# Kernel optimization log

Hardware: AMD Instinct MI355X
Metric: run time of the kernel (lower is better)

## Reference

```python
import jax, jax.numpy as jnp
from jax import lax
import numpy as np

D_MODEL = 1024
BATCH = 32
SEQ = 2048
DEPTH = 2
DEC_BATCH = 4
DEC_SEQ = 4096

GRID_W = 64
ATTN_HEADS = 8
ATTN_HEAD_DIM = 64
ATTN_WIDTH = ATTN_HEADS * ATTN_HEAD_DIM
WIN_ROWS = 8
WIN_COLS = 16
QBLK_COLS = 16
KBLK_COLS = QBLK_COLS + WIN_COLS
N_CBLK = GRID_W // QBLK_COLS
SSM_HEADS = 8
SSM_HEAD_DIM = 64
SSM_WIDTH = SSM_HEADS * SSM_HEAD_DIM
SSM_GROUPS = 2
SSM_STATE = 128
CONV_W = 5
CONV_DIM = SSM_WIDTH + 2 * SSM_GROUPS * SSM_STATE
CHUNK = 128
D_MIX = ATTN_WIDTH + SSM_WIDTH
D_IN_PROJ = 3 * ATTN_WIDTH + SSM_WIDTH + CONV_DIM + 2 * SSM_HEADS
SPLITS = [ATTN_WIDTH, 2 * ATTN_WIDTH, 3 * ATTN_WIDTH, 3 * ATTN_WIDTH + SSM_WIDTH,
          3 * ATTN_WIDTH + SSM_WIDTH + CONV_DIM]
D_FF = 2816
ALPHA = (2 * DEPTH) ** 0.25
BETA = (8 * DEPTH) ** -0.25
LN_EPS = 1e-5
RMS_EPS = 1e-6


def layer_norm(x, g, b):
    x32 = x.astype(jnp.float32)
    mu = jnp.mean(x32, axis=-1, keepdims=True)
    xc = x32 - mu
    var = jnp.mean(xc * xc, axis=-1, keepdims=True)
    y = xc * lax.rsqrt(var + LN_EPS) * g.astype(jnp.float32) + b.astype(jnp.float32)
    return y.astype(x.dtype)


def rms_norm(x, g):
    x32 = x.astype(jnp.float32)
    y = x32 * lax.rsqrt(jnp.mean(x32 * x32, axis=-1, keepdims=True) + RMS_EPS)
    return y * g.astype(jnp.float32)


def swiglu_ffn(x, w_gate, w_up, w_down):
    return (jax.nn.silu(x @ w_gate) * (x @ w_up)) @ w_down


def neighbourhood_attention(q, k, v, rpb):
    bsz, t, h, dh = q.shape
    rows = t // GRID_W
    kr = min(WIN_ROWS, rows)
    qcol = np.arange(GRID_W).reshape(N_CBLK, QBLK_COLS)
    kstart = np.clip(np.arange(N_CBLK) * QBLK_COLS - WIN_COLS // 2, 0, GRID_W - KBLK_COLS)
    kcol = kstart[:, None] + np.arange(KBLK_COLS)
    cstart = np.clip(qcol - WIN_COLS // 2, 0, GRID_W - WIN_COLS)
    col_valid = (kcol[:, None, :] >= cstart[:, :, None]) & (kcol[:, None, :] < cstart[:, :, None] + WIN_COLS)
    col_off = np.clip(kcol[:, None, :] - qcol[:, :, None] + WIN_COLS - 1, 0, 2 * WIN_COLS - 2)
    rpb_cols = jnp.where(col_valid, rpb[:, :, col_off].astype(jnp.float32), -jnp.inf)

    qg = q.reshape(bsz, rows, N_CBLK, QBLK_COLS, h, dh)
    kg_cols = k.reshape(bsz, rows, GRID_W, h, dh)[:, :, kcol]
    vg_cols = v.reshape(bsz, rows, GRID_W, h, dh)[:, :, kcol]

    def row_block(r):
        rs = jnp.clip(r - kr // 2, 0, rows - kr)
        k_blk = lax.dynamic_slice_in_dim(kg_cols, rs, kr, axis=1)
        v_blk = lax.dynamic_slice_in_dim(vg_cols, rs, kr, axis=1)
        q_blk = lax.dynamic_index_in_dim(qg, r, axis=1, keepdims=False)
        row_off = rs + jnp.arange(kr) - r + (WIN_ROWS - 1)
        bias = jnp.take(rpb_cols, row_off, axis=1).transpose(0, 2, 3, 1, 4)
        s = jnp.einsum('bjqhd,brjkhd->bhjqrk', q_blk, k_blk).astype(jnp.float32) + bias[None]
        p = jax.nn.softmax(s.reshape(s.shape[:4] + (kr * KBLK_COLS,)), axis=-1).reshape(s.shape)
        o = jnp.einsum('bhjqrk,brjkhd->bjqhd', p.astype(v.dtype), v_blk)
        return o.reshape(bsz, GRID_W, h, dh)

    out = lax.map(row_block, jnp.arange(rows))
    return jnp.moveaxis(out, 0, 1).reshape(bsz, t, h * dh)


def ssd_chunked(x, dt, a, b_mat, c_mat):
    bsz, t, h, p = x.shape
    g, n = b_mat.shape[2], b_mat.shape[3]
    e = h // g
    nc = t // CHUNK
    xd = (x.astype(jnp.float32) * dt[..., None]).reshape(bsz, nc, CHUNK, g, e, p)
    la = (dt * a).reshape(bsz, nc, CHUNK, g, e).transpose(0, 3, 4, 1, 2)
    a_cum = jnp.cumsum(la, axis=-1)
    bc = b_mat.astype(jnp.float32).reshape(bsz, nc, CHUNK, g, n)
    cc = c_mat.astype(jnp.float32).reshape(bsz, nc, CHUNK, g, n)
    cb = jnp.einsum('bclgn,bcsgn->bgcls', cc, bc)
    seg = a_cum[..., :, None] - a_cum[..., None, :]
    causal = np.tril(np.ones((CHUNK, CHUNK), dtype=bool))
    decay = jnp.exp(jnp.where(causal, seg, -jnp.inf))
    y_diag = jnp.einsum('bgcls,bgecls,bcsgep->bclgep', cb, decay, xd)
    decay_states = jnp.exp(a_cum[..., -1:] - a_cum)
    states = jnp.einsum('bclgn,bgecl,bclgep->bcgepn', bc, decay_states, xd)
    chunk_decay = jnp.exp(a_cum[..., -1])

    def step(hstate, inp):
        st, dec = inp
        return hstate * dec[..., None, None] + st, hstate

    _, prev = lax.scan(step, jnp.zeros_like(states[:, 0]),
                       (jnp.moveaxis(states, 1, 0), jnp.moveaxis(chunk_decay, 3, 0)))
    prev = jnp.moveaxis(prev, 0, 1)
    y_off = jnp.einsum('bclgn,bcgepn,bgecl->bclgep', cc, prev, jnp.exp(a_cum))
    return (y_diag + y_off).reshape(bsz, t, h, p)


def dwconv_centred(u, w, b):
    c = u.shape[-1]
    out = lax.conv_general_dilated(u, w[:, None, :].astype(u.dtype), window_strides=(1,),
                                   padding=[(CONV_W // 2, CONV_W // 2)],
                                   dimension_numbers=('NWC', 'WIO', 'NWC'), feature_group_count=c)
    return out + b


def ssd_mixer(z, xbc, dt_raw, conv_w, conv_b, dt_bias, a_log, d_skip, norm_g):
    bsz, t = z.shape[:2]
    xbc = jax.nn.silu(dwconv_centred(xbc, conv_w, conv_b))
    xs = xbc[..., :SSM_WIDTH].reshape(bsz, t, SSM_HEADS, SSM_HEAD_DIM)
    bm = xbc[..., SSM_WIDTH:SSM_WIDTH + SSM_GROUPS * SSM_STATE].reshape(bsz, t, SSM_GROUPS, SSM_STATE)
    cm = xbc[..., SSM_WIDTH + SSM_GROUPS * SSM_STATE:].reshape(bsz, t, SSM_GROUPS, SSM_STATE)
    dt = jax.nn.softplus(dt_raw.astype(jnp.float32).reshape(bsz, t, 2, SSM_HEADS) + dt_bias.astype(jnp.float32))
    a = -jnp.exp(a_log.astype(jnp.float32))
    y_f = ssd_chunked(xs, dt[:, :, 0], a[0], bm, cm)
    y_b = ssd_chunked(xs[:, ::-1], dt[:, ::-1, 1], a[1], bm[:, ::-1], cm[:, ::-1])[:, ::-1]
    y = y_f + y_b + d_skip.astype(jnp.float32)[:, None] * xs.astype(jnp.float32)
    y = y.reshape(bsz, t, SSM_WIDTH)
    return rms_norm(y * jax.nn.silu(z.astype(jnp.float32)), norm_g).astype(z.dtype)


def hybrid_mixer(x, w_in, conv_w, conv_b, dt_bias, a_log, d_skip, ssm_norm_g, attn_norm_g, rpb, w_out):
    bsz, t, _ = x.shape
    proj = x @ w_in
    q, k, v, z, xbc, dt_raw = jnp.split(proj, SPLITS, axis=-1)
    q = q.reshape(bsz, t, ATTN_HEADS, ATTN_HEAD_DIM) * (ATTN_HEAD_DIM ** -0.5)
    k = k.reshape(bsz, t, ATTN_HEADS, ATTN_HEAD_DIM)
    v = v.reshape(bsz, t, ATTN_HEADS, ATTN_HEAD_DIM)
    attn = rms_norm(neighbourhood_attention(q, k, v, rpb), attn_norm_g).astype(x.dtype)
    ssm = ssd_mixer(z, xbc, dt_raw, conv_w, conv_b, dt_bias, a_log, d_skip, ssm_norm_g)
    return jnp.concatenate([attn, ssm], axis=-1) @ w_out


def setup_inputs(seed: int = 0) -> dict:
    key = jax.random.key(seed)
    ks = jax.random.split(key, 26)
    nrm = lambda k, shape, s: jax.random.normal(k, shape, jnp.float32) * s
    dt0 = jnp.exp(jax.random.uniform(ks[10], (DEPTH, 2, SSM_HEADS), jnp.float32,
                                     minval=float(np.log(1e-3)), maxval=float(np.log(1e-1))))
    return {
        "x_prompt": nrm(ks[0], (BATCH, SEQ, D_MODEL), 1.0),
        "x_sample": nrm(ks[1], (DEC_BATCH, DEC_SEQ, D_MODEL), 1.0),
        "ffn1_w_gate": nrm(ks[2], (DEPTH, D_MODEL, D_FF), D_MODEL ** -0.5),
        "ffn1_w_up": nrm(ks[3], (DEPTH, D_MODEL, D_FF), D_MODEL ** -0.5),
        "ffn1_w_down": nrm(ks[4], (DEPTH, D_FF, D_MODEL), BETA * D_FF ** -0.5),
        "ln1_g": 1.0 + nrm(ks[5], (DEPTH, D_MODEL), 0.02),
        "ln1_b": nrm(ks[6], (DEPTH, D_MODEL), 0.02),
        "w_in": nrm(ks[7], (DEPTH, D_MODEL, D_IN_PROJ), D_MODEL ** -0.5),
        "conv_w": nrm(ks[8], (DEPTH, CONV_W, CONV_DIM), CONV_W ** -0.5),
        "conv_b": nrm(ks[9], (DEPTH, CONV_DIM), 0.01),
        "dt_bias": dt0 + jnp.log(-jnp.expm1(-dt0)),
        "a_log": jnp.log(jax.random.uniform(ks[11], (DEPTH, 2, SSM_HEADS), jnp.float32, minval=1.0, maxval=16.0)),
        "d_skip": 1.0 + nrm(ks[12], (DEPTH, SSM_HEADS), 0.02),
        "ssm_norm_g": 1.0 + nrm(ks[13], (DEPTH, SSM_WIDTH), 0.02),
        "attn_norm_g": 1.0 + nrm(ks[14], (DEPTH, ATTN_WIDTH), 0.02),
        "rpb": nrm(ks[15], (DEPTH, ATTN_HEADS, 2 * WIN_ROWS - 1, 2 * WIN_COLS - 1), 0.1),
        "w_out": nrm(ks[16], (DEPTH, D_MIX, D_MODEL), BETA * D_MIX ** -0.5),
        "ln2_g": 1.0 + nrm(ks[17], (DEPTH, D_MODEL), 0.02),
        "ln2_b": nrm(ks[18], (DEPTH, D_MODEL), 0.02),
        "ffn2_w_gate": nrm(ks[19], (DEPTH, D_MODEL, D_FF), D_MODEL ** -0.5),
        "ffn2_w_up": nrm(ks[20], (DEPTH, D_MODEL, D_FF), D_MODEL ** -0.5),
        "ffn2_w_down": nrm(ks[21], (DEPTH, D_FF, D_MODEL), BETA * D_FF ** -0.5),
        "ln3_g": 1.0 + nrm(ks[22], (DEPTH, D_MODEL), 0.02),
        "ln3_b": nrm(ks[23], (DEPTH, D_MODEL), 0.02),
    }


def reference(x_prompt, x_sample, ffn1_w_gate, ffn1_w_up, ffn1_w_down, ln1_g, ln1_b, w_in, conv_w, conv_b,
              dt_bias, a_log, d_skip, ssm_norm_g, attn_norm_g, rpb, w_out, ln2_g, ln2_b,
              ffn2_w_gate, ffn2_w_up, ffn2_w_down, ln3_g, ln3_b):
    def trunk(x):
        for l in range(DEPTH):
            x = layer_norm(ALPHA * x + 0.5 * swiglu_ffn(x, ffn1_w_gate[l], ffn1_w_up[l], ffn1_w_down[l]),
                           ln1_g[l], ln1_b[l])
            mix = hybrid_mixer(x, w_in[l], conv_w[l], conv_b[l], dt_bias[l], a_log[l], d_skip[l],
                               ssm_norm_g[l], attn_norm_g[l], rpb[l], w_out[l])
            x = layer_norm(ALPHA * x + mix, ln2_g[l], ln2_b[l])
            x = layer_norm(ALPHA * x + 0.5 * swiglu_ffn(x, ffn2_w_gate[l], ffn2_w_up[l], ffn2_w_down[l]),
                           ln3_g[l], ln3_b[l])
        return x

    y_prompt = trunk(x_prompt)
    y_sample = trunk(x_sample)
    return (y_prompt, y_sample)
```

## Files before the change

kernel.hip:

```cpp
#include <hip/hip_runtime.h>
#include <hip/hip_cooperative_groups.h>
#include <cstdio>
#include <cstdint>
namespace cg = cooperative_groups;
namespace pg8 {
#define PG8_LAS __attribute__((address_space(3)))
typedef unsigned short bf16_t;
typedef short bf16x8 __attribute__((ext_vector_type(8)));
typedef float f32x4 __attribute__((ext_vector_type(4)));
typedef unsigned u32x4 __attribute__((ext_vector_type(4)));
constexpr int BM = 256, BK = 64, HALF = 128, HTB = HALF * BK * 2  , STAGE_BYTES = 8 * HTB, NXCD = 8, WGM = 8;

__host__ __device__ __forceinline__ int lds_byte(int r, int c) { const int st = (r >> 4) * 2 + (c >> 5), rr = r & 15, cc = c & 31, ob = rr * 64 + cc * 2; return st * 1024 + (ob ^ (((ob >> 9) & 1) << 5)); }
__host__ __device__ __forceinline__ void stage_rc(int b, int& R, int& C) { const int st = b / 1024, sb = b % 1024, swz = sb ^ (((sb >> 9) & 1) << 5); R = (st >> 1) * 16 + swz / 64; C = (st & 1) * 32 + (swz % 64) / 2; }
__host__ __device__ __forceinline__ int perm32(int rho) { const int n = rho >> 4, i = rho & 15; return 8 * (i >> 2) + 4 * n + (i & 3); }

struct Unit { int pm, pn; };
struct Gemm { const bf16_t* A; const bf16_t* Bt; int M, N, K; };

struct StaticOrder {
    int nM, nN, nwg, G, c;
    __host__ __device__ void init(int M, int N, int G_, int c_) { nM = M / BM; nN = N / BM; nwg = nM * nN; G = G_; c = c_; }
    __host__ __device__ bool next(int i, Unit& u) const {
        const long L = (long)i * G + c; if (L >= nwg) return false;
// ... 404 lines not shown
          for (int e = 0; e < 8; ++e) Lw[8192 + tok * 64 + 8 * part + e] = o[e];
          if (part == 0) { const float dtv = softplus_f(DT[(size_t)m * 16 + dir * 8 + h] + dtb); Lw[10240 + tok] = dtv; Lw[10272 + tok] = expf(dtv * a); }
        }
        __syncthreads();
        for (int i = 0; i < 32; ++i) {
            const int ti = dir == 0 ? i : 31 - i;
            const float d = Lw[10272 + ti], dtv = Lw[10240 + ti], xv = Lw[8192 + ti * 64 + p], xdt = xv * dtv;
            float y = 0.f;
#pragma unroll
            for (int k4 = 0; k4 < 8; ++k4) { const f32x4 bv = *(const LAS f32x4*)(Lw + ti * 128 + 32 * nq + 4 * k4), cv = *(const LAS f32x4*)(Lw + 4096 + ti * 128 + 32 * nq + 4 * k4);
#pragma unroll
                for (int e = 0; e < 4; ++e) { s[4 * k4 + e] = s[4 * k4 + e] * d + xdt * bv[e]; y += s[4 * k4 + e] * cv[e]; } }
            y += __shfl_xor(y, 16); y += __shfl_xor(y, 32);
            if (nq == 0) atomicAdd(Y + (size_t)(s0 + tbase + ti) * 512 + h * 64 + p, y + (dir == 0 ? dskip * xv : 0.f));
        }
    }
}

__device__ __forceinline__ void attn_naive_unit(int m, int wave, int lane, const bf16* QKV, const float* rpb, const float* gattn, bf16* MIX, LAS float* Ps, volatile LAS float* exch, int parity) {
    const int h = wave; int s0, T; seq_of_row(m, s0, T);
    const int tl = m - s0, r = tl >> 6, qc = tl & 63, rows = T >> 6;
    const int cstart = min(max(qc - 8, 0), 48), rs = min(max(r - 4, 0), rows - 8);
    float q[64];
    { const bf16* qp = QKV + (size_t)m * 1536 + h * 64;
#pragma unroll
      for (int i = 0; i < 8; ++i) { const u32x4 v = *(const u32x4*)(qp + 8 * i); q[8 * i] = bf_lo(v.x); q[8 * i + 1] = bf_hi(v.x); q[8 * i + 2] = bf_lo(v.y); q[8 * i + 3] = bf_hi(v.y);
          q[8 * i + 4] = bf_lo(v.z); q[8 * i + 5] = bf_hi(v.z); q[8 * i + 6] = bf_lo(v.w); q[8 * i + 7] = bf_hi(v.w); } }
    float sc[2];
#pragma unroll
    for (int k2 = 0; k2 < 2; ++k2) { const int kk = lane + 64 * k2, kri = kk >> 4, kci = kk & 15; const int kt = s0 + (rs + kri) * 64 + cstart + kci;
        const bf16* kp = QKV + (size_t)kt * 1536 + 512 + h * 64; float d = 0.f;
#pragma unroll
        for (int i = 0; i < 8; ++i) { const u32x4 v = *(const u32x4*)(kp + 8 * i);
            d += q[8 * i] * bf_lo(v.x) + q[8 * i + 1] * bf_hi(v.x) + q[8 * i + 2] * bf_lo(v.y) + q[8 * i + 3] * bf_hi(v.y) + q[8 * i + 4] * bf_lo(v.z) + q[8 * i + 5] * bf_hi(v.z) + q[8 * i + 6] * bf_lo(v.w) + q[8 * i + 7] * bf_hi(v.w); }
        sc[k2] = d + rpb[h * 465 + (rs + kri - r + 7) * 31 + (cstart + kci - qc + 15)]; }
    const float mx = wave_max(fmaxf(sc[0], sc[1]));
    const float p0 = __expf(sc[0] - mx), p1 = __expf(sc[1] - mx);
    const float inv = 1.f / wave_sum(p0 + p1);
    Ps[lane] = p0 * inv; Ps[lane + 64] = p1 * inv;
    LDS_WAIT(); asm volatile("" ::: "memory");
    float o = 0.f; const bf16* vbase = QKV + 1024 + h * 64 + lane;
#pragma unroll 4
    for (int kk = 0; kk < 128; kk += 4) { const f32x4 pv = *(const LAS f32x4*)(Ps + kk); const int kt = s0 + (rs + (kk >> 4)) * 64 + cstart + (kk & 15);
#pragma unroll
        for (int e = 0; e < 4; ++e) o += pv[e] * bf2f(vbase[(size_t)(kt + e) * 1536]); }
    const float ssq = wave_sum(o * o);
    if (lane == 0) exch[parity * 8 + h] = ssq;
    __syncthreads();
    float tot = 0.f;
#pragma unroll
    for (int i = 0; i < 8; ++i) tot += exch[parity * 8 + i];
    const float scl = 1.f / sqrtf(tot * (1.f / 512.f) + RMS_EPS);
    MIX[(size_t)m * 1024 + h * 64 + lane] = f2bf(o * scl * gattn[h * 64 + lane]);
}


typedef short bf16x8v __attribute__((ext_vector_type(8)));
typedef short s16x4v __attribute__((ext_vector_type(4)));
#define MFMA16(a, b, c) __builtin_amdgcn_mfma_f32_16x16x32_bf16((a), (b), (c), 0, 0, 0)
constexpr int VPITCH = 144, VHEAD = 512 * VPITCH;
__device__ __forceinline__ void attn_fast_unit(int u, const bf16* QKV, const float* TB  , const float* gattn, bf16* MIX, float* SSQA, LAS unsigned char* lds, int tid, int wave, int lane) {
    const int hp = u / 1280, gr = u % 1280;
    int s0, rows, r;
    if (gr < 1024) { s0 = (gr >> 5) * 2048; r = gr & 31; rows = 32; } else { const int g2 = gr - 1024; s0 = MPROMPT + (g2 >> 6) * 4096; r = g2 & 63; rows = 64; }
    const int rs = min(max(r - 4, 0), rows - 8);
    __syncthreads();
    { u32x4 v[16];
#pragma unroll
      for (int i = 0; i < 16; ++i) { const int id = i * 512 + tid, c = id & 7, key = (id >> 3) & 511, hh = id >> 12;
          v[i] = *(const u32x4*)(QKV + (size_t)(s0 + rs * 64 + key) * 1536 + 1024 + (2 * hp + hh) * 64 + 8 * c); }
#pragma unroll
      for (int i = 0; i < 16; ++i) { const int id = i * 512 + tid, c = id & 7, key = (id >> 3) & 511, hh = id >> 12;
          *(LAS u32x4*)(lds + hh * VHEAD + key * VPITCH + 16 * c) = v[i]; } }
    __syncthreads();
    const int hh = wave >> 2, j = wave & 3, h = 2 * hp + hh, fr = lane & 15, fq = lane >> 4;
    const int kstart = j == 0 ? 0 : (j == 1 ? 8 : (j == 2 ? 24 : 32));
    const int qtok = s0 + r * 64 + 16 * j + fr;
    const bf16x8v q0 = *(const bf16x8v*)(QKV + (size_t)qtok * 1536 + h * 64 + 8 * fq), q1 = *(const bf16x8v*)(QKV + (size_t)qtok * 1536 + h * 64 + 32 + 8 * fq);
    f32x4 sacc[16];
    const float* tb = TB + (size_t)((h * 4 + j) * 15 + (rs - r + 7)) * 512 + fr * 32 + 4 * fq;
#pragma unroll
    for (int kt = 0; kt < 16; ++kt) { const int kri = kt >> 1; const size_t ktok = (size_t)(s0 + (rs + kri) * 64 + kstart + 16 * (kt & 1) + fr);
        const bf16x8v k0 = *(const bf16x8v*)(QKV + ktok * 1536 + 512 + h * 64 + 8 * fq), k1 = *(const bf16x8v*)(QKV + ktok * 1536 + 512 + h * 64 + 32 + 8 * fq);
        f32x4 a = {0.f, 0.f, 0.f, 0.f}; a = MFMA16(k0, q0, a); a = MFMA16(k1, q1, a);
        sacc[kt] = a + *(const f32x4*)(tb + kri * 512 + 16 * (kt & 1)); }
    float mx = -INFINITY;
#pragma unroll
    for (int kt = 0; kt < 16; ++kt) mx = fmaxf(mx, fmaxf(fmaxf(sacc[kt][0], sacc[kt][1]), fmaxf(sacc[kt][2], sacc[kt][3])));
    mx = fmaxf(mx, __shfl_xor(mx, 16)); mx = fmaxf(mx, __shfl_xor(mx, 32));
    float l = 0.f;
#pragma unroll
    for (int kt = 0; kt < 16; ++kt) {
#pragma unroll
        for (int i = 0; i < 4; ++i) { const float pz = __builtin_amdgcn_exp2f(sacc[kt][i] - mx); sacc[kt][i] = pz; l += pz; } }
    l += __shfl_xor(l, 16); l += __shfl_xor(l, 32);
    f32x4 o[4];
#pragma unroll
    for (int dt = 0; dt < 4; ++dt) o[dt] = (f32x4){0.f, 0.f, 0.f, 0.f};
    const LAS unsigned char* vb = lds + hh * VHEAD + (kstart + 4 * fq + ((lane & 15) >> 2)) * VPITCH + 8 * (lane & 3);
#pragma unroll
    for (int ks = 0; ks < 8; ++ks) {
        u32x4 pw; pw.x = pkbf(sacc[2 * ks][0], sacc[2 * ks][1]); pw.y = pkbf(sacc[2 * ks][2], sacc[2 * ks][3]); pw.z = pkbf(sacc[2 * ks + 1][0], sacc[2 * ks + 1][1]); pw.w = pkbf(sacc[2 * ks + 1][2], sacc[2 * ks + 1][3]);
        const bf16x8v pf = __builtin_bit_cast(bf16x8v, pw);
#pragma unroll
        for (int dt = 0; dt < 4; ++dt) {
            const s16x4v lo = __builtin_amdgcn_ds_read_tr16_b64_v4i16((LAS s16x4v*)(vb + ks * 64 * VPITCH + 32 * dt));
            const s16x4v hi = __builtin_amdgcn_ds_read_tr16_b64_v4i16((LAS s16x4v*)(vb + (ks * 64 + 16) * VPITCH + 32 * dt));
            const bf16x8v vf = __builtin_shufflevector(lo, hi, 0, 1, 2, 3, 4, 5, 6, 7);
            o[dt] = MFMA16(vf, pf, o[dt]); } }
    const float inv = 1.f / l; float ssq = 0.f;
#pragma unroll
    for (int dt = 0; dt < 4; ++dt) { o[dt] = o[dt] * inv; ssq += (o[dt][0] * o[dt][0] + o[dt][1] * o[dt][1]) + (o[dt][2] * o[dt][2] + o[dt][3] * o[dt][3]); }
    ssq += __shfl_xor(ssq, 16); ssq += __shfl_xor(ssq, 32);
    if (fq == 0) atomicAdd(SSQA + qtok, ssq);
#pragma unroll
    for (int dt = 0; dt < 4; ++dt) { const f32x4 gv = *(const f32x4*)(gattn + h * 64 + 16 * dt + 4 * fq); const f32x4 ov = o[dt] * gv;
        u32x2 w; w.x = pkbf(ov[0], ov[1]); w.y = pkbf(ov[2], ov[3]); *(u32x2*)(MIX + (size_t)qtok * 1024 + h * 64 + 16 * dt + 4 * fq) = w; }
}

typedef float f32x16 __attribute__((ext_vector_type(16)));
#define MFMA32(a, b, c) __builtin_amdgcn_mfma_f32_32x32x16_bf16((a), (b), (c), 0, 0, 0)
constexpr float LOG2E = 1.4426950408889634f;
constexpr int TPITCH = 272;
__device__ __forceinline__ void conv_item(int it, const bf16* RAW, const float* DTraw, const float* cw, const float* cb, const float* dt_bias, const float* a_log,
                                          bf16* XT, bf16* BT, bf16* BTOK, bf16* CTOK, float* CUM, float* DTA, float* WST, LAS unsigned char* lds, int tid, int wave, int lane) {
    const int ck = it >> 3, sl = it & 7, m0 = ck * 128; int s0, T; seq_of_row(m0, s0, T); const int tl0 = m0 - s0;
    const int cg = tid & 15, tg = tid >> 4, c0 = 128 * sl + 8 * cg;
    float x[8][8];
#pragma unroll
    for (int i = 0; i < 8; ++i) { const int tt = tl0 + 4 * tg - 2 + i; u32x4 v = {0u, 0u, 0u, 0u};
        if (tt >= 0 && tt < T) v = *(const u32x4*)(RAW + (size_t)(s0 + tt) * 1024 + c0);
        x[i][0] = bf_lo(v.x); x[i][1] = bf_hi(v.x); x[i][2] = bf_lo(v.y); x[i][3] = bf_hi(v.y); x[i][4] = bf_lo(v.z); x[i][5] = bf_hi(v.z); x[i][6] = bf_lo(v.w); x[i][7] = bf_hi(v.w); }
    float o[4][8];
    { const f32x4 b0 = *(const f32x4*)(cb + c0), b1 = *(const f32x4*)(cb + c0 + 4);
#pragma unroll
      for (int tk = 0; tk < 4; ++tk) { o[tk][0] = b0[0]; o[tk][1] = b0[1]; o[tk][2] = b0[2]; o[tk][3] = b0[3]; o[tk][4] = b1[0]; o[tk][5] = b1[1]; o[tk][6] = b1[2]; o[tk][7] = b1[3]; }
#pragma unroll
      for (int j = 0; j < 5; ++j) { const f32x4 w0 = *(const f32x4*)(cw + j * 1024 + c0), w1 = *(const f32x4*)(cw + j * 1024 + c0 + 4);
#pragma unroll
          for (int tk = 0; tk < 4; ++tk) { o[tk][0] += x[tk + j][0] * w0[0]; o[tk][1] += x[tk + j][1] * w0[1]; o[tk][2] += x[tk + j][2] * w0[2]; o[tk][3] += x[tk + j][3] * w0[3];
              o[tk][4] += x[tk + j][4] * w1[0]; o[tk][5] += x[tk + j][5] * w1[1]; o[tk][6] += x[tk + j][6] * w1[2]; o[tk][7] += x[tk + j][7] * w1[3]; } }
#pragma unroll
      for (int tk = 0; tk < 4; ++tk)
#pragma unroll
          for (int e = 0; e < 8; ++e) o[tk][e] = silu_f(o[tk][e]); }
    __syncthreads();
    if (sl >= 4) { bf16* dst = (sl < 6 ? BTOK : CTOK) + (size_t)(m0 + 4 * tg) * 256 + 128 * (sl & 1) + 8 * cg;
#pragma unroll
        for (int tk = 0; tk < 4; ++tk) { u32x4 w; w.x = pkbf(o[tk][0], o[tk][1]); w.y = pkbf(o[tk][2], o[tk][3]); w.z = pkbf(o[tk][4], o[tk][5]); w.w = pkbf(o[tk][6], o[tk][7]); *(u32x4*)(dst + (size_t)tk * 256) = w; } }
    if (sl < 6) {
#pragma unroll
        for (int e = 0; e < 8; ++e) { u32x2 w; w.x = pkbf(o[0][e], o[1][e]); w.y = pkbf(o[2][e], o[3][e]); *(LAS u32x2*)(lds + (8 * cg + e) * TPITCH + 8 * tg) = w; }
        __syncthreads();
        bf16* dbase = sl < 4 ? XT + ((size_t)ck * 512 + 128 * sl) * 128 : BT + ((size_t)ck * 256 + 128 * (sl - 4)) * 128;
#pragma unroll
        for (int i = 0; i < 4; ++i) { const int id = i * 512 + tid, row = id >> 4, pc = id & 15; *(u32x4*)(dbase + (size_t)row * 128 + 8 * pc) = *(const LAS u32x4*)(lds + row * TPITCH + 16 * pc); }
    }
    if (sl == 0) {
#pragma unroll
        for (int q = 0; q < 2; ++q) { const int sr = 2 * wave + q, dir = sr >> 3;
            const float a = -expf(a_log[sr]) * LOG2E, bias = dt_bias[sr];
            const float dt0 = softplus_f(DTraw[(size_t)(m0 + 2 * lane) * 16 + sr] + bias), dt1 = softplus_f(DTraw[(size_t)(m0 + 2 * lane + 1) * 16 + sr] + bias);
            const float v0 = dt0 * a, v1 = dt1 * a; float inc = v0 + v1;
#pragma unroll
            for (int ofs = 1; ofs < 64; ofs <<= 1) { const float t = __shfl_up(inc, ofs); if (lane >= ofs) inc += t; }
            const float excl = inc - (v0 + v1), total = __shfl(inc, 63);
            float c0_, c1_;
            if (dir == 0) { c0_ = excl + v0; c1_ = inc; } else { c0_ = total - excl; c1_ = total - excl - v0; }
            const float tot = total;
            const size_t off = ((size_t)ck * 16 + sr) * 128 + 2 * lane;
            *(pg8::f32x2e*)(CUM + off) = (pg8::f32x2e){c0_, c1_}; *(pg8::f32x2e*)(DTA + off) = (pg8::f32x2e){dt0, dt1};
            *(pg8::f32x2e*)(WST + off) = (pg8::f32x2e){__builtin_amdgcn_exp2f(tot - c0_) * dt0, __builtin_amdgcn_exp2f(tot - c1_) * dt1}; }
    }
}
__device__ __forceinline__ void s12_unit(int u, const bf16* XT, const bf16* BT, const float* CUM, const float* WST, bf16* PREV, int wave, int lane) {
    int b, h, dir, c0, nc;
    if (u < 64) { b = u >> 4; h = (u & 15) >> 1; dir = u & 1; c0 = 512 + b * 32; nc = 32; } else { const int v = u - 64; b = v >> 4; h = (v & 15) >> 1; dir = v & 1; c0 = b * 16; nc = 16; }
    const int g = h >> 2, sr = dir * 8 + h, pt = wave >> 2, nt = wave & 3, r = lane & 31, hh = lane >> 5;
    f32x16 prev;
#pragma unroll
    for (int i = 0; i < 16; ++i) prev[i] = 0.f;
    for (int ci = 0; ci < nc; ++ci) { const int ck = dir == 0 ? c0 + ci : c0 + nc - 1 - ci;
        bf16* pp = PREV + (((size_t)ck * 8 + h) * 2 + dir) * 8192 + (32 * pt + r) * 128 + 32 * nt + 4 * hh;
#pragma unroll
        for (int q = 0; q < 4; ++q) { u32x2 w; w.x = pkbf(prev[4 * q], prev[4 * q + 1]); w.y = pkbf(prev[4 * q + 2], prev[4 * q + 3]); *(u32x2*)(pp + 8 * q) = w; }
        f32x16 st;
#pragma unroll
        for (int i = 0; i < 16; ++i) st[i] = 0.f;
        const bf16* bp = BT + ((size_t)ck * 256 + 128 * g + 32 * nt + r) * 128 + 8 * hh;
        const bf16* xp = XT + ((size_t)ck * 512 + 64 * h + 32 * pt + r) * 128 + 8 * hh;
        const float* wp = WST + ((size_t)ck * 16 + sr) * 128 + 8 * hh;
#pragma unroll
        for (int kk = 0; kk < 8; ++kk) { const bf16x8v bf = *(const bf16x8v*)(bp + 16 * kk); const u32x4 xr = *(const u32x4*)(xp + 16 * kk);
            const f32x4 w0 = *(const f32x4*)(wp + 16 * kk), w1 = *(const f32x4*)(wp + 16 * kk + 4);
            u32x4 xw; xw.x = pkbf(bf_lo(xr.x) * w0[0], bf_hi(xr.x) * w0[1]); xw.y = pkbf(bf_lo(xr.y) * w0[2], bf_hi(xr.y) * w0[3]);
            xw.z = pkbf(bf_lo(xr.z) * w1[0], bf_hi(xr.z) * w1[1]); xw.w = pkbf(bf_lo(xr.w) * w1[2], bf_hi(xr.w) * w1[3]);
            st = MFMA32(bf, __builtin_bit_cast(bf16x8v, xw), st); }
        const float cd = __builtin_amdgcn_exp2f(CUM[((size_t)ck * 16 + sr) * 128 + (dir == 0 ? 127 : 0)]);
        prev = prev * cd + st;
    }
}
constexpr int S3_BM = 0, S3_CM = 34816, S3_XT = 69632, S3_CUM = 139264, S3_DT = 143360;
__device__ __forceinline__ void s3_unit(int u, const bf16* XT, const bf16* BTOK, const bf16* CTOK, const float* CUM, const float* DTA, const bf16* PREV, const bf16* Zb, const float* d_skip, const float* gssm,
                                        bf16* MIX, float* SSQS, LAS unsigned char* lds, int tid, int wave, int lane_) {
    int lane = lane_; asm volatile("" : "+v"(lane));
    const int ck = u >> 1, g = u & 1, m0 = ck * 128;
    __syncthreads();
    { asm volatile("" : "+v"(tid));
      u32x4 vb[4], vc[4], vx[8];
#pragma unroll
      for (int i = 0; i < 4; ++i) { const int id = i * 512 + tid, row = id >> 4, pc = id & 15; vb[i] = *(const u32x4*)(BTOK + (size_t)(m0 + row) * 256 + 128 * g + 8 * pc); vc[i] = *(const u32x4*)(CTOK + (size_t)(m0 + row) * 256 + 128 * g + 8 * pc); }
#pragma unroll
      for (int i = 0; i < 8; ++i) { const int id = i * 512 + tid, row = id >> 4, pc = id & 15; vx[i] = *(const u32x4*)(XT + ((size_t)ck * 512 + 256 * g + row) * 128 + 8 * pc); }
      const int a4 = tid & 255, hl_ = a4 >> 6, dr_ = (a4 >> 5) & 1, e4 = a4 & 31;
      const f32x4 vs = *(const f32x4*)((tid < 256 ? CUM : DTA) + ((size_t)ck * 16 + dr_ * 8 + 4 * g + hl_) * 128 + 4 * e4);
#pragma unroll
      for (int i = 0; i < 4; ++i) { const int id = i * 512 + tid, row = id >> 4, pc = id & 15; *(LAS u32x4*)(lds + S3_BM + row * TPITCH + 16 * pc) = vb[i]; *(LAS u32x4*)(lds + S3_CM + row * TPITCH + 16 * pc) = vc[i]; }
#pragma unroll
      for (int i = 0; i < 8; ++i) { const int id = i * 512 + tid, row = id >> 4, pc = id & 15; *(LAS u32x4*)(lds + S3_XT + row * TPITCH + 16 * pc) = vx[i]; }
      *(LAS f32x4*)(lds + (tid < 256 ? S3_CUM : S3_DT) + ((hl_ * 2 + dr_) * 128 + 4 * e4) * 4) = vs; }
    __syncthreads();
    const int hl = wave >> 1, half = wave & 1, h = 4 * g + hl, r = lane & 31, hh = lane >> 5;
    const float dskip = d_skip[h];
    const LAS float* cumf = (const LAS float*)(lds + S3_CUM) + (hl * 2) * 128; const LAS float* cumb = cumf + 128;
    const LAS float* dtf = (const LAS float*)(lds + S3_DT) + (hl * 2) * 128; const LAS float* dtb = dtf + 128;
    for (int lbi = 0; lbi < 2; ++lbi) { const int lb = 2 * half + lbi, l = 32 * lb + r;
        const float Af_l = cumf[l], Sb_l = cumb[l];
        bf16x8v cf[8];
#pragma unroll
        for (int kk = 0; kk < 8; ++kk) cf[kk] = *(const LAS bf16x8v*)(lds + S3_CM + l * TPITCH + 32 * kk + 16 * hh);
        f32x16 yacc[2];
#pragma unroll
        for (int pb = 0; pb < 2; ++pb)
#pragma unroll
            for (int i = 0; i < 16; ++i) yacc[pb][i] = 0.f;
#pragma unroll
        for (int sb = 0; sb < 4; ++sb) {
            f32x16 cbt;
#pragma unroll
            for (int i = 0; i < 16; ++i) cbt[i] = 0.f;
#pragma unroll
            for (int kk = 0; kk < 8; ++kk) { const bf16x8v bmf = *(const LAS bf16x8v*)(lds + S3_BM + (32 * sb + r) * TPITCH + 32 * kk + 16 * hh); cbt = MFMA32(bmf, cf[kk], cbt); }
#pragma unroll
            for (int q = 0; q < 4; ++q) { const int sbase = 32 * sb + 8 * q + 4 * hh;
                const f32x4 af = *(const LAS f32x4*)(cumf + sbase), sbv = *(const LAS f32x4*)(cumb + sbase), df = *(const LAS f32x4*)(dtf + sbase), db = *(const LAS f32x4*)(dtb + sbase);
#pragma unroll
                for (int e = 0; e < 4; ++e) { const int sidx = sbase + e;
                    const float fw = sidx <= l ? __builtin_amdgcn_exp2f(Af_l - af[e]) * df[e] : 0.f;
                    const float bw = sidx >= l ? __builtin_amdgcn_exp2f(Sb_l - sbv[e]) * db[e] : 0.f;
                    cbt[4 * q + e] = cbt[4 * q + e] * (fw + bw) + (sidx == l ? dskip : 0.f); } }
#pragma unroll
            for (int ks = 0; ks < 2; ++ks) {
                u32x4 gw_; gw_.x = pkbf(cbt[8 * ks], cbt[8 * ks + 1]); gw_.y = pkbf(cbt[8 * ks + 2], cbt[8 * ks + 3]); gw_.z = pkbf(cbt[8 * ks + 4], cbt[8 * ks + 5]); gw_.w = pkbf(cbt[8 * ks + 6], cbt[8 * ks + 7]);
                const bf16x8v gf = __builtin_bit_cast(bf16x8v, gw_);
#pragma unroll
                for (int pb = 0; pb < 2; ++pb) { const LAS unsigned char* xa = lds + S3_XT + (64 * hl + 32 * pb + r) * TPITCH + 2 * (32 * sb + 16 * ks + 4 * hh);
                    const s16x4v lo = *(const LAS s16x4v*)xa, hi = *(const LAS s16x4v*)(xa + 16);
                    yacc[pb] = MFMA32(__builtin_shufflevector(lo, hi, 0, 1, 2, 3, 4, 5, 6, 7), gf, yacc[pb]); } }
        }
#pragma unroll
        for (int dir = 0; dir < 2; ++dir) { const float el = __builtin_amdgcn_exp2f(dir == 0 ? Af_l : Sb_l);
#pragma unroll
            for (int pb = 0; pb < 2; ++pb) { f32x16 ua;
#pragma unroll
                for (int i = 0; i < 16; ++i) ua[i] = 0.f;
                const bf16* pp = PREV + (((size_t)ck * 8 + h) * 2 + dir) * 8192 + (32 * pb + r) * 128 + 8 * hh;
#pragma unroll
                for (int kk = 0; kk < 8; ++kk) { const bf16x8v pf = *(const bf16x8v*)(pp + 16 * kk); ua = MFMA32(pf, cf[kk], ua); }
                yacc[pb] = yacc[pb] + ua * el; } }
        const size_t mrow = (size_t)(m0 + l); float ssq = 0.f;
#pragma unroll
        for (int pb = 0; pb < 2; ++pb)
#pragma unroll
            for (int q = 0; q < 4; ++q) { const int pc = h * 64 + 32 * pb + 8 * q + 4 * hh; const u32x2 zv = *(const u32x2*)(Zb + mrow * 512 + pc); const f32x4 gv = *(const f32x4*)(gssm + pc);
                const float v0 = yacc[pb][4 * q] * silu_f(bf_lo(zv.x)), v1 = yacc[pb][4 * q + 1] * silu_f(bf_hi(zv.x)), v2 = yacc[pb][4 * q + 2] * silu_f(bf_lo(zv.y)), v3 = yacc[pb][4 * q + 3] * silu_f(bf_hi(zv.y));
                ssq += (v0 * v0 + v1 * v1) + (v2 * v2 + v3 * v3);
                u32x2 w; w.x = pkbf(v0 * gv[0], v1 * gv[1]); w.y = pkbf(v2 * gv[2], v3 * gv[3]); *(u32x2*)(MIX + mrow * 1024 + 512 + pc) = w; }
        ssq += __shfl_xor(ssq, 32);
        if (hh == 0) atomicAdd(SSQS + mrow, ssq);
    }
}

__device__ __forceinline__ void gate_norm_row(int m, int lane, const float* Y, const bf16* Z, const float* g, bf16* MIX) {
    const f32x4 y0 = *(const f32x4*)(Y + (size_t)m * 512 + 8 * lane), y1 = *(const f32x4*)(Y + (size_t)m * 512 + 8 * lane + 4);
    const u32x4 zv = *(const u32x4*)(Z + (size_t)m * 512 + 8 * lane);
    float v[8] = {y0[0] * silu_f(bf_lo(zv.x)), y0[1] * silu_f(bf_hi(zv.x)), y0[2] * silu_f(bf_lo(zv.y)), y0[3] * silu_f(bf_hi(zv.y)),
                  y1[0] * silu_f(bf_lo(zv.z)), y1[1] * silu_f(bf_hi(zv.z)), y1[2] * silu_f(bf_lo(zv.w)), y1[3] * silu_f(bf_hi(zv.w))};
    float ss = 0.f;
#pragma unroll
    for (int e = 0; e < 8; ++e) ss += v[e] * v[e];
    const float scl = 1.f / sqrtf(wave_sum(ss) * (1.f / 512.f) + RMS_EPS);
    const f32x4 g0 = *(const f32x4*)(g + 8 * lane), g1 = *(const f32x4*)(g + 8 * lane + 4);
    u32x4 w; w.x = pkbf(v[0] * scl * g0[0], v[1] * scl * g0[1]); w.y = pkbf(v[2] * scl * g0[2], v[3] * scl * g0[3]);
    w.z = pkbf(v[4] * scl * g1[0], v[5] * scl * g1[1]); w.w = pkbf(v[6] * scl * g1[2], v[7] * scl * g1[3]);
    *(u32x4*)(MIX + (size_t)m * 1024 + 512 + 8 * lane) = w;
}

#define FRESH_IDS() int tid = threadIdx.x; asm volatile("" : "+v"(tid)); int G = gridDim.x, bx = blockIdx.x; asm volatile("" : "+s"(G), "+s"(bx)); \
    const int lane = tid & 63, wave = __builtin_amdgcn_readfirstlane(tid >> 6), gw = bx * NWAVES + wave, NGW = G * NWAVES; (void)gw; (void)lane; (void)NGW; \
    unsigned char* ws = KWS(); float* out = KOUT(); (void)out; \
    bf16* XB = (bf16*)(ws + WS_XB); bf16* Hb = (bf16*)(ws + WS_H); bf16* QKV = (bf16*)(ws + WS_QKV); bf16* Zb = (bf16*)(ws + WS_Z); bf16* RAW = (bf16*)(ws + WS_RAW); \
    float* Yb = (float*)(ws + WS_Y); float* DTb = (float*)(ws + WS_DT); (void)XB; (void)Hb; (void)QKV; (void)Zb; (void)RAW; (void)Yb; (void)DTb
template <int l> __device__ __forceinline__ void layer_body(LAS unsigned char* lds) {
    cg::grid_group grid = cg::this_grid();
        { FRESH_IDS(); pg8::Gemm g{XB, (const bf16*)(ws + WS_W + (size_t)l * W_LAYER + OW_GU1), M, NGU, D}; pg8::StaticOrder S; S.init(M, NGU, (int)gridDim.x, (int)blockIdx.x); pg8::EpiSwiGLU E{Hb, FF};
          pg8::gemm_phase<pg8::EpiSwiGLU, pg8::StaticOrder, true, true>(lds, g, S, E); }
        grid.sync();
        { FRESH_IDS(); pg8::Gemm g{Hb, (const bf16*)(ws + WS_W + (size_t)l * W_LAYER + OW_D1), M, D, FF}; pg8::StaticOrder S; S.init(M, D, (int)gridDim.x, (int)blockIdx.x);
          pg8::EpiResidBf E{XB, 0.5f};
          pg8::gemm_phase<pg8::EpiResidBf, pg8::StaticOrder, true, true>(lds, g, S, E); }
        grid.sync();
        { FRESH_IDS(); const float* g_ = KIN(5) + l * D; const float* b_ = KIN(6) + l * D;
          for (int m = gw; m < M; m += NGW) ln_row_bf(XB + (size_t)m * D, nullptr, g_, b_, lane);
          const f32x4 z4 = {0.f, 0.f, 0.f, 0.f};
          f32x4* sz = (f32x4*)(ws + WS_SSQ); for (int i = bx * NT + tid; i < 2 * M / 4; i += G * NT) sz[i] = z4; }
        grid.sync();
        { FRESH_IDS(); pg8::Gemm g{XB, (const bf16*)(ws + WS_W + (size_t)l * W_LAYER + OW_IN), M, NIN, D}; pg8::StaticOrder S; S.init(M, NIN, (int)gridDim.x, (int)blockIdx.x); pg8::EpiProj E{QKV, Zb, RAW, DTb};
          pg8::gemm_phase<pg8::EpiProj, pg8::StaticOrder, true, true>(lds, g, S, E); }
        grid.sync();
#ifndef MIXREP
#define MIXREP 1
#endif
        for (int rep = 0; rep < MIXREP; ++rep) {
        if (rep > 0) { { FRESH_IDS(); const f32x4 z4 = {0.f, 0.f, 0.f, 0.f}; f32x4* sz = (f32x4*)(ws + WS_SSQ); for (int i = bx * NT + tid; i < 2 * M / 4; i += G * NT) sz[i] = z4; } grid.sync(); }
        { FRESH_IDS();
          for (int it = bx; it < 640 * 8; it += G)
              conv_item(it, RAW, DTb, KIN(8) + (size_t)l * 5 * 1024, KIN(9) + l * 1024, KIN(10) + l * 16, KIN(11) + l * 16, (bf16*)(ws + WS_XT), (bf16*)(ws + WS_BT), (bf16*)(ws + WS_BTOK), (bf16*)(ws + WS_CTOK),
                        (float*)(ws + WS_CUM), (float*)(ws + WS_DTA), (float*)(ws + WS_WST), lds, tid, wave, lane);
          { const int per = (5120 + G - 1) / G; const int u0 = bx * per, u1 = min(u0 + per, 5120);
            for (int u = u0; u < u1; ++u) attn_fast_unit(u, QKV, (const float*)(ws + WS_TB) + (size_t)l * 8 * 4 * 15 * 512, KIN(14) + l * 512, (bf16*)out, (float*)(ws + WS_SSQ), lds, tid, wave, lane); } }
        grid.sync();
        { FRESH_IDS();
          for (int i = 0; i < 3; ++i) { int u = bx + i * G; if (G == 256 && i == 2) u = (bx >= 64 && bx < 128) ? 512 + bx - 64 : 576; if (u >= 576) break;
              s12_unit(u, (const bf16*)(ws + WS_XT), (const bf16*)(ws + WS_BT), (const float*)(ws + WS_CUM), (const float*)(ws + WS_WST), (bf16*)(ws + WS_PREV), wave, lane); } }
        grid.sync();
        { FRESH_IDS();
          for (int u = bx; u < 1280; u += G)
              s3_unit(u, (const bf16*)(ws + WS_XT), (const bf16*)(ws + WS_BTOK), (const bf16*)(ws + WS_CTOK), (const float*)(ws + WS_CUM), (const float*)(ws + WS_DTA), (const bf16*)(ws + WS_PREV), Zb,
                      KIN(12) + l * 8, KIN(13) + l * 512, (bf16*)out, (float*)(ws + WS_SSQ) + M, lds, tid, wave, lane); }
        grid.sync();
        }
        { FRESH_IDS(); const float* ssq = (const float*)(ws + WS_SSQ);
          for (int m = gw; m < M; m += NGW) { const float sa = 1.f / sqrtf(ssq[m] * (1.f / 512.f) + RMS_EPS), ss = 1.f / sqrtf(ssq[M + m] * (1.f / 512.f) + RMS_EPS);
              u32x4* rowp = (u32x4*)((bf16*)out + (size_t)m * 1024) + lane;
#pragma unroll
              for (int hf = 0; hf < 2; ++hf) { const float f = hf ? ss : sa; u32x4 v = rowp[64 * hf];
                  v.x = pkbf(bf_lo(v.x) * f, bf_hi(v.x) * f); v.y = pkbf(bf_lo(v.y) * f, bf_hi(v.y) * f); v.z = pkbf(bf_lo(v.z) * f, bf_hi(v.z) * f); v.w = pkbf(bf_lo(v.w) * f, bf_hi(v.w) * f); rowp[64 * hf] = v; } } }
        grid.sync();
        { FRESH_IDS(); pg8::Gemm g{(const bf16*)out, (const bf16*)(ws + WS_W + (size_t)l * W_LAYER + OW_OUT), M, D, D}; pg8::StaticOrder S; S.init(M, D, (int)gridDim.x, (int)blockIdx.x); pg8::EpiResidBf E{XB, 1.0f};
          pg8::gemm_phase<pg8::EpiResidBf, pg8::StaticOrder, true, true>(lds, g, S, E); }
        grid.sync();
        { FRESH_IDS(); const float* g_ = KIN(17) + l * D; const float* b_ = KIN(18) + l * D;
          for (int m = gw; m < M; m += NGW) ln_row_bf(XB + (size_t)m * D, nullptr, g_, b_, lane); }
        grid.sync();
        { FRESH_IDS(); pg8::Gemm g{XB, (const bf16*)(ws + WS_W + (size_t)l * W_LAYER + OW_GU2), M, NGU, D}; pg8::StaticOrder S; S.init(M, NGU, (int)gridDim.x, (int)blockIdx.x); pg8::EpiSwiGLU E{Hb, FF};
          pg8::gemm_phase<pg8::EpiSwiGLU, pg8::StaticOrder, true, true>(lds, g, S, E); }
        grid.sync();
        { FRESH_IDS(); pg8::Gemm g{Hb, (const bf16*)(ws + WS_W + (size_t)l * W_LAYER + OW_D2), M, D, FF}; pg8::StaticOrder S; S.init(M, D, (int)gridDim.x, (int)blockIdx.x); pg8::EpiResidBf E{XB, 0.5f};
          pg8::gemm_phase<pg8::EpiResidBf, pg8::StaticOrder, true, true>(lds, g, S, E); }
        grid.sync();
        { FRESH_IDS(); const float* g_ = KIN(22) + l * D; const float* b_ = KIN(23) + l * D;
          for (int m = gw; m < M; m += NGW) ln_row_bf(XB + (size_t)m * D, l == 1 ? out + (size_t)m * D : nullptr, g_, b_, lane); }
        if (l == 0) grid.sync();
}

__global__ void __launch_bounds__(NT, 2) fwd_mega(Params P) {
    extern __shared__ __attribute__((aligned(16))) unsigned char lds_raw[];
    LAS unsigned char* lds = (LAS unsigned char*)lds_raw;
    cg::grid_group grid = cg::this_grid();
    { FRESH_IDS(); LAS float* scr = (LAS float*)(lds + wave * 16384);
      for (int it = gw; it < 2 * IT_LAYER; it += NGW) prologue_item(ws, it, scr, lane);
      { float* TBw = (float*)(ws + WS_TB);
        for (int i = bx * NT + tid; i < 2 * 8 * 4 * 15 * 512; i += G * NT) { const int kc = i & 31, q = (i >> 5) & 15; int t = i >> 9; const int ro = t % 15; t /= 15; const int j = t & 3; t >>= 2; const int h = t & 7, l = t >> 3;
            const int kstart = j == 0 ? 0 : (j == 1 ? 8 : (j == 2 ? 24 : 32)), qcol = 16 * j + q, kcol = kstart + kc, cst = min(max(qcol - 8, 0), 48);
            const bool valid = kcol >= cst && kcol < cst + 16;
            TBw[i] = valid ? 1.4426950408889634f * KIN(15)[((l * 8 + h) * 15 + ro) * 31 + (kcol - qcol + 15)] : -INFINITY; } }
      for (int m = gw; m < M; m += NGW) { const float* src = m < MPROMPT ? KIN(0) + (size_t)m * D : KIN(1) + (size_t)(m - MPROMPT) * D; row_to_bf16(src, XB + (size_t)m * D, lane); } }
    grid.sync();

    layer_body<0>(lds);
    layer_body<1>(lds);
}

extern "C" void kernel_launch(void* const* d_in, const int* in_sizes, int n_in, void* d_out, int out_size, void* d_ws, size_t ws_size, hipStream_t stream) {
    static int grid_blocks = 0;
    if (grid_blocks == 0) {
        if (n_in != 24 || out_size != M * D || ws_size < WS_END) { fprintf(stderr, "kernel_launch: unexpected shapes (n_in %d out %d ws %zu)\n", n_in, out_size, ws_size); grid_blocks = -1; return; }
        int dev = 0, cus = 0, per_cu = 0;
        (void)hipGetDevice(&dev); (void)hipDeviceGetAttribute(&cus, hipDeviceAttributeMultiprocessorCount, dev);
        if (hipFuncSetAttribute((const void*)fwd_mega, hipFuncAttributeMaxDynamicSharedMemorySize, LDS_BYTES) != hipSuccess) { fprintf(stderr, "kernel_launch: hipFuncSetAttribute failed\n"); grid_blocks = -1; return; }
        if (hipOccupancyMaxActiveBlocksPerMultiprocessor(&per_cu, (const void*)fwd_mega, NT, LDS_BYTES) != hipSuccess || per_cu < 1) { fprintf(stderr, "kernel_launch: occupancy query gave %d\n", per_cu); per_cu = 1; }
        (void)hipGetLastError();
        grid_blocks = cus * per_cu;
    }
    if (grid_blocks < 0) return;
    Params p{};
    for (int i = 0; i < 24; ++i) p.in[i] = (const float*)d_in[i];
    p.out = (float*)d_out; p.ws = (unsigned char*)d_ws;
    void* args[] = {&p};
    hipError_t e = hipLaunchCooperativeKernel((const void*)fwd_mega, dim3(grid_blocks), dim3(NT), args, LDS_BYTES, stream);
    if (e != hipSuccess) fprintf(stderr, "cooperative launch failed: %s (grid %d)\n", hipGetErrorString(e), grid_blocks);
}
```

Baseline: 9.885 ms.

## Tile XT/BT/PREV layouts for coalesced MFMA loads and prefetch s12 chunk operands

Changes the XT, BT and PREV scratch layouts from row-major 128-wide rows to 32-row by 8-element tiles, so each lane's MFMA operand load lands in a contiguous 512-element block. The conv writer, the s3 loader and the s3 PREV reader are updated to the new layout. The s12 chunk-state recurrence now prefetches the next chunk's B, X and weight operands into registers before computing the current chunk, hiding global load latency behind the MFMAs. The WST weights are stored as bf16 instead of fp32, which halves their traffic but loses precision. Holding two operand sets at once increases register pressure.

```diff
diff --git a/kernel.hip b/kernel.hip
--- a/kernel.hip
+++ b/kernel.hip
@@ -580,9 +580,10 @@
 #pragma unroll
         for (int e = 0; e < 8; ++e) { u32x2 w; w.x = pkbf(o[0][e], o[1][e]); w.y = pkbf(o[2][e], o[3][e]); *(LAS u32x2*)(lds + (8 * cg + e) * TPITCH + 8 * tg) = w; }
         __syncthreads();
-        bf16* dbase = sl < 4 ? XT + ((size_t)ck * 512 + 128 * sl) * 128 : BT + ((size_t)ck * 256 + 128 * (sl - 4)) * 128;
-#pragma unroll
-        for (int i = 0; i < 4; ++i) { const int id = i * 512 + tid, row = id >> 4, pc = id & 15; *(u32x4*)(dbase + (size_t)row * 128 + 8 * pc) = *(const LAS u32x4*)(lds + row * TPITCH + 16 * pc); }
+        bf16* dbase = sl < 4 ? XT + ((size_t)ck * 16 + 4 * sl) * 4096 : BT + ((size_t)ck * 8 + 4 * (sl - 4)) * 4096;
+#pragma unroll
+        for (int i = 0; i < 4; ++i) { const int r_ = tid & 31, pc = (tid >> 5) & 15;
+            *(u32x4*)(dbase + (size_t)i * 4096 + (pc * 32 + r_) * 8) = *(const LAS u32x4*)(lds + (32 * i + r_) * TPITCH + 16 * pc); }
     }
     if (sl == 0) {
 #pragma unroll
@@ -598,34 +599,42 @@
             const float tot = total;
             const size_t off = ((size_t)ck * 16 + sr) * 128 + 2 * lane;
             *(pg8::f32x2e*)(CUM + off) = (pg8::f32x2e){c0_, c1_}; *(pg8::f32x2e*)(DTA + off) = (pg8::f32x2e){dt0, dt1};
-            *(pg8::f32x2e*)(WST + off) = (pg8::f32x2e){__builtin_amdgcn_exp2f(tot - c0_) * dt0, __builtin_amdgcn_exp2f(tot - c1_) * dt1}; }
-    }
-}
-__device__ __forceinline__ void s12_unit(int u, const bf16* XT, const bf16* BT, const float* CUM, const float* WST, bf16* PREV, int wave, int lane) {
+            ((unsigned*)WST)[off >> 1] = pkbf(__builtin_amdgcn_exp2f(tot - c0_) * dt0, __builtin_amdgcn_exp2f(tot - c1_) * dt1); }
+    }
+}
+struct S12Ops { bf16x8v bf[8]; u32x4 xr[8]; u32x4 w[8]; };
+__device__ __forceinline__ void s12_load(S12Ops& o, int ck, int g, int h, int sr, int pt, int nt, int r, int hh, const bf16* XT, const bf16* BT, const bf16* WSTb) {
+    const bf16* bp = BT + ((size_t)ck * 8 + 4 * g + nt) * 4096 + (hh * 32 + r) * 8;
+    const bf16* xp = XT + ((size_t)ck * 16 + 2 * h + pt) * 4096 + (hh * 32 + r) * 8;
+    const bf16* wp = WSTb + ((size_t)ck * 16 + sr) * 128 + 8 * hh;
+#pragma unroll
+    for (int kk = 0; kk < 8; ++kk) { o.bf[kk] = *(const bf16x8v*)(bp + kk * 512); o.xr[kk] = *(const u32x4*)(xp + kk * 512); o.w[kk] = *(const u32x4*)(wp + 16 * kk); }
+}
+__device__ __forceinline__ void s12_unit(int u, const bf16* XT, const bf16* BT, const float* CUM, const bf16* WSTb, bf16* PREV, int wave, int lane) {
     int b, h, dir, c0, nc;
     if (u < 64) { b = u >> 4; h = (u & 15) >> 1; dir = u & 1; c0 = 512 + b * 32; nc = 32; } else { const int v = u - 64; b = v >> 4; h = (v & 15) >> 1; dir = v & 1; c0 = b * 16; nc = 16; }
     const int g = h >> 2, sr = dir * 8 + h, pt = wave >> 2, nt = wave & 3, r = lane & 31, hh = lane >> 5;
     f32x16 prev;
 #pragma unroll
     for (int i = 0; i < 16; ++i) prev[i] = 0.f;
+    S12Ops cur; s12_load(cur, dir == 0 ? c0 : c0 + nc - 1, g, h, sr, pt, nt, r, hh, XT, BT, WSTb);
     for (int ci = 0; ci < nc; ++ci) { const int ck = dir == 0 ? c0 + ci : c0 + nc - 1 - ci;
-        bf16* pp = PREV + (((size_t)ck * 8 + h) * 2 + dir) * 8192 + (32 * pt + r) * 128 + 32 * nt + 4 * hh;
-#pragma unroll
-        for (int q = 0; q < 4; ++q) { u32x2 w; w.x = pkbf(prev[4 * q], prev[4 * q + 1]); w.y = pkbf(prev[4 * q + 2], prev[4 * q + 3]); *(u32x2*)(pp + 8 * q) = w; }
+        S12Ops nxt; { const int cin = ci + 1 < nc ? ci + 1 : ci; s12_load(nxt, dir == 0 ? c0 + cin : c0 + nc - 1 - cin, g, h, sr, pt, nt, r, hh, XT, BT, WSTb); }
+        const float cd = __builtin_amdgcn_exp2f(CUM[((size_t)ck * 16 + sr) * 128 + (dir == 0 ? 127 : 0)]);
+        bf16* pp = PREV + (((size_t)ck * 8 + h) * 2 + dir) * 8192 + pt * 4096 + r * 8 + 4 * hh;
+#pragma unroll
+        for (int q = 0; q < 4; ++q) { u32x2 w; w.x = pkbf(prev[4 * q], prev[4 * q + 1]); w.y = pkbf(prev[4 * q + 2], prev[4 * q + 3]);
+            *(u32x2*)(pp + ((2 * nt + (q >> 1)) * 2 + (q & 1)) * 256) = w; }
         f32x16 st;
 #pragma unroll
         for (int i = 0; i < 16; ++i) st[i] = 0.f;
-        const bf16* bp = BT + ((size_t)ck * 256 + 128 * g + 32 * nt + r) * 128 + 8 * hh;
-        const bf16* xp = XT + ((size_t)ck * 512 + 64 * h + 32 * pt + r) * 128 + 8 * hh;
-        const float* wp = WST + ((size_t)ck * 16 + sr) * 128 + 8 * hh;
-#pragma unroll
-        for (int kk = 0; kk < 8; ++kk) { const bf16x8v bf = *(const bf16x8v*)(bp + 16 * kk); const u32x4 xr = *(const u32x4*)(xp + 16 * kk);
-            const f32x4 w0 = *(const f32x4*)(wp + 16 * kk), w1 = *(const f32x4*)(wp + 16 * kk + 4);
-            u32x4 xw; xw.x = pkbf(bf_lo(xr.x) * w0[0], bf_hi(xr.x) * w0[1]); xw.y = pkbf(bf_lo(xr.y) * w0[2], bf_hi(xr.y) * w0[3]);
-            xw.z = pkbf(bf_lo(xr.z) * w1[0], bf_hi(xr.z) * w1[1]); xw.w = pkbf(bf_lo(xr.w) * w1[2], bf_hi(xr.w) * w1[3]);
-            st = MFMA32(bf, __builtin_bit_cast(bf16x8v, xw), st); }
-        const float cd = __builtin_amdgcn_exp2f(CUM[((size_t)ck * 16 + sr) * 128 + (dir == 0 ? 127 : 0)]);
+#pragma unroll
+        for (int kk = 0; kk < 8; ++kk) { const u32x4 xr = cur.xr[kk], wv = cur.w[kk];
+            u32x4 xw; xw.x = pkbf(bf_lo(xr.x) * bf_lo(wv.x), bf_hi(xr.x) * bf_hi(wv.x)); xw.y = pkbf(bf_lo(xr.y) * bf_lo(wv.y), bf_hi(xr.y) * bf_hi(wv.y));
+            xw.z = pkbf(bf_lo(xr.z) * bf_lo(wv.z), bf_hi(xr.z) * bf_hi(wv.z)); xw.w = pkbf(bf_lo(xr.w) * bf_lo(wv.w), bf_hi(xr.w) * bf_hi(wv.w));
+            st = MFMA32(cur.bf[kk], __builtin_bit_cast(bf16x8v, xw), st); }
         prev = prev * cd + st;
+        cur = nxt;
     }
 }
 constexpr int S3_BM = 0, S3_CM = 34816, S3_XT = 69632, S3_CUM = 139264, S3_DT = 143360;
@@ -639,13 +648,13 @@
 #pragma unroll
       for (int i = 0; i < 4; ++i) { const int id = i * 512 + tid, row = id >> 4, pc = id & 15; vb[i] = *(const u32x4*)(BTOK + (size_t)(m0 + row) * 256 + 128 * g + 8 * pc); vc[i] = *(const u32x4*)(CTOK + (size_t)(m0 + row) * 256 + 128 * g + 8 * pc); }
 #pragma unroll
-      for (int i = 0; i < 8; ++i) { const int id = i * 512 + tid, row = id >> 4, pc = id & 15; vx[i] = *(const u32x4*)(XT + ((size_t)ck * 512 + 256 * g + row) * 128 + 8 * pc); }
+      for (int i = 0; i < 8; ++i) { const int r_ = tid & 31, pc = (tid >> 5) & 15; vx[i] = *(const u32x4*)(XT + ((size_t)ck * 16 + 8 * g + i) * 4096 + (pc * 32 + r_) * 8); }
       const int a4 = tid & 255, hl_ = a4 >> 6, dr_ = (a4 >> 5) & 1, e4 = a4 & 31;
       const f32x4 vs = *(const f32x4*)((tid < 256 ? CUM : DTA) + ((size_t)ck * 16 + dr_ * 8 + 4 * g + hl_) * 128 + 4 * e4);
 #pragma unroll
       for (int i = 0; i < 4; ++i) { const int id = i * 512 + tid, row = id >> 4, pc = id & 15; *(LAS u32x4*)(lds + S3_BM + row * TPITCH + 16 * pc) = vb[i]; *(LAS u32x4*)(lds + S3_CM + row * TPITCH + 16 * pc) = vc[i]; }
 #pragma unroll
-      for (int i = 0; i < 8; ++i) { const int id = i * 512 + tid, row = id >> 4, pc = id & 15; *(LAS u32x4*)(lds + S3_XT + row * TPITCH + 16 * pc) = vx[i]; }
+      for (int i = 0; i < 8; ++i) { const int r_ = tid & 31, pc = (tid >> 5) & 15; *(LAS u32x4*)(lds + S3_XT + (32 * i + r_) * TPITCH + 16 * pc) = vx[i]; }
       *(LAS f32x4*)(lds + (tid < 256 ? S3_CUM : S3_DT) + ((hl_ * 2 + dr_) * 128 + 4 * e4) * 4) = vs; }
     __syncthreads();
     const int hl = wave >> 1, half = wave & 1, h = 4 * g + hl, r = lane & 31, hh = lane >> 5;
@@ -692,9 +701,9 @@
             for (int pb = 0; pb < 2; ++pb) { f32x16 ua;
 #pragma unroll
                 for (int i = 0; i < 16; ++i) ua[i] = 0.f;
-                const bf16* pp = PREV + (((size_t)ck * 8 + h) * 2 + dir) * 8192 + (32 * pb + r) * 128 + 8 * hh;
-#pragma unroll
-                for (int kk = 0; kk < 8; ++kk) { const bf16x8v pf = *(const bf16x8v*)(pp + 16 * kk); ua = MFMA32(pf, cf[kk], ua); }
+                const bf16* pp = PREV + (((size_t)ck * 8 + h) * 2 + dir) * 8192 + pb * 4096 + (hh * 32 + r) * 8;
+#pragma unroll
+                for (int kk = 0; kk < 8; ++kk) { const bf16x8v pf = *(const bf16x8v*)(pp + kk * 512); ua = MFMA32(pf, cf[kk], ua); }
                 yacc[pb] = yacc[pb] + ua * el; } }
         const size_t mrow = (size_t)(m0 + l); float ssq = 0.f;
 #pragma unroll
@@ -760,7 +769,7 @@
         grid.sync();
         { FRESH_IDS();
           for (int i = 0; i < 3; ++i) { int u = bx + i * G; if (G == 256 && i == 2) u = (bx >= 64 && bx < 128) ? 512 + bx - 64 : 576; if (u >= 576) break;
-              s12_unit(u, (const bf16*)(ws + WS_XT), (const bf16*)(ws + WS_BT), (const float*)(ws + WS_CUM), (const float*)(ws + WS_WST), (bf16*)(ws + WS_PREV), wave, lane); } }
+              s12_unit(u, (const bf16*)(ws + WS_XT), (const bf16*)(ws + WS_BT), (const float*)(ws + WS_CUM), (const bf16*)(ws + WS_WST), (bf16*)(ws + WS_PREV), wave, lane); } }
         grid.sync();
         { FRESH_IDS();
           for (int u = bx; u < 1280; u += G)
```

After: 9.653 ms. 2.3% less time.
